# Performance work log

Hardware: AMD Instinct MI355X
Metric: run time of the kernel (lower is better)

The kernel has to match this reference:

```python
import jax, jax.numpy as jnp
from jax import lax
import numpy as np


D_MODEL = 1024
BATCH = 16
SEQ = 2048
DEPTH = 4

GRID_W = 64
CTX_LEN = 256
N_MIXERS = 4
EPS = 1e-6
ROPE_THETA = 10000.0
NEG_INF = -1e30
Q_BLOCK = 128
HEAD_DIM = 64
D_FF = -(-(8 * D_MODEL) // (3 * 256)) * 256
SWA_HEADS = D_MODEL // HEAD_DIM
SWA_KV_HEADS = 4
SWA_WINDOW = 128
NA_HEADS = D_MODEL // HEAD_DIM
NA_KH = 8
NA_KW = 16
NA_QCB = 16
NA_SLAB = 2 * NA_KW
POOL_WINDOWS = (2, 4, 8, 16)
POOL_GROUPS = len(POOL_WINDOWS)
POOL_DG = D_MODEL // POOL_GROUPS
MLA_HEADS = 16
MLA_NOPE = 64
MLA_ROPE = 32
MLA_V = 64
MLA_Q_RANK = 256
MLA_KV_RANK = 128


def n_layers_of(m):
    return len(range(m, DEPTH, N_MIXERS))


def rms_norm(x, g):
    xf = x.astype(jnp.float32)
    y = xf * lax.rsqrt(jnp.mean(xf * xf, axis=-1, keepdims=True) + EPS)
    return (y * g.astype(jnp.float32)).astype(x.dtype)


def modulate(x, g, shift, scale):
    return rms_norm(x, g) * (1 + scale) + shift


def rope_1d(x, pos):
    half = x.shape[-1] // 2
    freqs = ROPE_THETA ** (-jnp.arange(half, dtype=jnp.float32) / half)
    ang = pos.astype(jnp.float32)[:, None] * freqs[None, :]
    cos = jnp.cos(ang)[:, None, :]
    sin = jnp.sin(ang)[:, None, :]
    xf = x.astype(jnp.float32)
    x1, x2 = xf[..., :half], xf[..., half:]
    return jnp.concatenate([x1 * cos - x2 * sin, x1 * sin + x2 * cos], -1).astype(x.dtype)


def rope_2d_axial(x, length):
    t = jnp.arange(length)
    d = x.shape[-1] // 2
    return jnp.concatenate([rope_1d(x[..., :d], t // GRID_W), rope_1d(x[..., d:], t % GRID_W)], -1)


def softmax_f32(s, sink=None):
    if sink is None:
        return jax.nn.softmax(s, axis=-1)
    sink = jnp.broadcast_to(sink, s.shape[:-1] + (1,))
    return jax.nn.softmax(jnp.concatenate([s, sink], -1), axis=-1)[..., :-1]


def swiglu(h, w_gu, w_down):
    gu = h @ w_gu
    return (jax.nn.silu(gu[..., :D_FF]) * gu[..., D_FF:]) @ w_down


def swa_mixer(a_lat, a_ctx, w_qkv, g_q, g_k, sink, w_o, need_ctx):
    B, L, _ = a_lat.shape
    Lc = a_ctx.shape[1]
    Hq, Hk, dh = SWA_HEADS, SWA_KV_HEADS, HEAD_DIM
    G = Hq // Hk
    nq, nk = Hq * dh, Hk * dh
    scale = dh ** -0.5
    qkv = a_lat @ w_qkv
    q = rope_2d_axial(rms_norm(qkv[..., :nq].reshape(B, L, Hq, dh), g_q), L)
    k = rope_2d_axial(rms_norm(qkv[..., nq:nq + nk].reshape(B, L, Hk, dh), g_k), L)
    v = qkv[..., nq + nk:].reshape(B, L, Hk, dh)
    kv_c = a_ctx @ w_qkv[:, nq:]
    k_c = rms_norm(kv_c[..., :nk].reshape(B, Lc, Hk, dh), g_k)
    v_c = kv_c[..., nk:].reshape(B, Lc, Hk, dh)
    sink_g = sink.astype(jnp.float32).reshape(Hk, G)[None, :, :, None, None]
    nb = L // Q_BLOCK
    span = Q_BLOCK + 2 * SWA_WINDOW
    pad = ((0, 0), (SWA_WINDOW, SWA_WINDOW), (0, 0), (0, 0))
    k_p = jnp.pad(k, pad)
    v_p = jnp.pad(v, pad)
    q_blocks = jnp.moveaxis(q.reshape(B, nb, Q_BLOCK, Hk, G, dh), 1, 0)
    ctx_valid = jnp.ones((Q_BLOCK, Lc), bool)

    def block(args):
        b, q_b = args
        start = b * Q_BLOCK
        k_b = jnp.concatenate([lax.dynamic_slice_in_dim(k_p, start, span, 1), k_c], 1)
        v_b = jnp.concatenate([lax.dynamic_slice_in_dim(v_p, start, span, 1), v_c], 1)
        q_pos = start + jnp.arange(Q_BLOCK)
        k_pos = start - SWA_WINDOW + jnp.arange(span)
        valid = (jnp.abs(q_pos[:, None] - k_pos[None, :]) <= SWA_WINDOW) & (k_pos >= 0) & (k_pos < L)
        valid = jnp.concatenate([valid, ctx_valid], 1)
        s = jnp.einsum('bqhgd,bkhd->bhgqk', q_b, k_b, preferred_element_type=jnp.float32) * scale
        p = softmax_f32(jnp.where(valid, s, NEG_INF), sink_g).astype(v_b.dtype)
        return jnp.einsum('bhgqk,bkhd->bqhgd', p, v_b)

    o = lax.map(block, (jnp.arange(nb), q_blocks))
    y_lat = jnp.moveaxis(o, 0, 1).reshape(B, L, nq) @ w_o
    y_ctx = None
    if need_ctx:
        q_c = rms_norm((a_ctx @ w_qkv[:, :nq]).reshape(B, Lc, Hk, G, dh), g_q)
        s = jnp.einsum('bqhgd,bkhd->bhgqk', q_c, k_c, preferred_element_type=jnp.float32) * scale
        p = softmax_f32(s, sink_g).astype(v_c.dtype)
        y_ctx = jnp.einsum('bhgqk,bkhd->bqhgd', p, v_c).reshape(B, Lc, nq) @ w_o
    return y_lat, y_ctx


def na_mixer(a_lat, a_ctx, w_qkv, g_q, g_k, rpb, w_o, need_ctx):
    B, L, _ = a_lat.shape
    Lc = a_ctx.shape[1]
    H, dh = NA_HEADS, HEAD_DIM
    n = H * dh
    scale = dh ** -0.5
    rows = L // GRID_W
    kh = min(NA_KH, rows)
    qkv = a_lat @ w_qkv
    q = rms_norm(qkv[..., :n].reshape(B, rows, GRID_W, H, dh), g_q)
    k = rms_norm(qkv[..., n:2 * n].reshape(B, rows, GRID_W, H, dh), g_k)
    v = qkv[..., 2 * n:].reshape(B, rows, GRID_W, H, dh)
    kv_c = a_ctx @ w_qkv[:, n:]
    k_c = rms_norm(kv_c[..., :n].reshape(B, Lc, H, dh), g_k)
    v_c = kv_c[..., n:].reshape(B, Lc, H, dh)
    ncb = GRID_W // NA_QCB
    q_col = np.arange(GRID_W).reshape(ncb, NA_QCB)
    slab0 = [int(s) for s in np.clip(np.arange(ncb) * NA_QCB - NA_KW // 2, 0, GRID_W - NA_SLAB)]
    col_start = np.clip(q_col - NA_KW // 2, 0, GRID_W - NA_KW)
    key_col = np.asarray(slab0)[:, None] + np.arange(NA_SLAB)
    kc3 = key_col[:, None, :]
    col_valid = (kc3 >= col_start[..., None]) & (kc3 < col_start[..., None] + NA_KW)
    dc_idx = (np.clip(kc3 - q_col[..., None], -(NA_KW - 1), NA_KW - 1) + NA_KW - 1)[:, :, None, :]
    nkey = kh * NA_SLAB
    valid_lat = np.broadcast_to(col_valid[:, :, None, :], (ncb, NA_QCB, kh, NA_SLAB)).reshape(ncb, NA_QCB, nkey)
    valid = jnp.asarray(np.concatenate([valid_lat, np.ones((ncb, NA_QCB, Lc), bool)], -1))
    rpb_f = rpb.astype(jnp.float32)

    def slabs(t):
        return jnp.stack([t[:, :, s:s + NA_SLAB] for s in slab0], 1).reshape(B, ncb, nkey, H, dh)

    def row_step(args):
        r, q_r = args
        r0 = jnp.clip(r - kh // 2, 0, rows - kh)
        k_s = slabs(lax.dynamic_slice_in_dim(k, r0, kh, 1))
        v_s = slabs(lax.dynamic_slice_in_dim(v, r0, kh, 1))
        dr_idx = (r0 + jnp.arange(kh) - r + NA_KH - 1)[None, None, :, None]
        bias = rpb_f[:, dr_idx, dc_idx].reshape(H, ncb, NA_QCB, nkey)
        q_b = q_r.reshape(B, ncb, NA_QCB, H, dh)
        s_lat = jnp.einsum('bjqhd,bjkhd->bhjqk', q_b, k_s, preferred_element_type=jnp.float32) * scale + bias
        s_ctx = jnp.einsum('bjqhd,bkhd->bhjqk', q_b, k_c, preferred_element_type=jnp.float32) * scale
        p = softmax_f32(jnp.where(valid, jnp.concatenate([s_lat, s_ctx], -1), NEG_INF)).astype(v.dtype)
        o = (jnp.einsum('bhjqk,bjkhd->bjqhd', p[..., :nkey], v_s)
             + jnp.einsum('bhjqk,bkhd->bjqhd', p[..., nkey:], v_c))
        return o.reshape(B, GRID_W, H, dh)

    o = lax.map(row_step, (jnp.arange(rows), jnp.moveaxis(q, 1, 0)))
    y_lat = jnp.moveaxis(o, 0, 1).reshape(B, L, n) @ w_o
    y_ctx = None
    if need_ctx:
        q_c = rms_norm((a_ctx @ w_qkv[:, :n]).reshape(B, Lc, H, dh), g_q)
        s = jnp.einsum('bqhd,bkhd->bhqk', q_c, k_c, preferred_element_type=jnp.float32) * scale
        p = softmax_f32(s).astype(v_c.dtype)
        y_ctx = jnp.einsum('bhqk,bkhd->bqhd', p, v_c).reshape(B, Lc, n) @ w_o
    return y_lat, y_ctx


def multi_pool(h):
    B, L, _ = h.shape
    hf = h.astype(jnp.float32)
    cs = jnp.pad(lax.cumsum(hf, axis=1), ((0, 0), (1, 0), (0, 0)))
    t = jnp.arange(L)
    outs = []
    for g, w in enumerate(POOL_WINDOWS):
        lo = jnp.clip(t - w // 2, 0, L)
        hi = jnp.clip(t - w // 2 + w, 0, L)
        cg = cs[..., g * POOL_DG:(g + 1) * POOL_DG]
        outs.append((cg[:, hi] - cg[:, lo]) / (hi - lo).astype(jnp.float32)[None, :, None])
    return (jnp.concatenate(outs, -1) - hf).astype(h.dtype)


def pool_mixer(a_lat, a_ctx, w, b, scale, need_ctx):
    def mix(h):
        B, L, _ = h.shape
        p = multi_pool(h).reshape(B, L, POOL_GROUPS, POOL_DG)
        y = jnp.einsum('blgc,gcd->blgd', p, w) + b
        return y.reshape(B, L, D_MODEL) * scale
    return mix(a_lat), (mix(a_ctx) if need_ctx else None)


def mla_mixer(a_lat, a_ctx, w_a, g_cq, g_ckv, w_uq, w_ukv, g_q, g_k, w_o, need_ctx):
    H, dn, dr, dv = MLA_HEADS, MLA_NOPE, MLA_ROPE, MLA_V
    dqk = dn + dr
    qr = MLA_Q_RANK
    scale = dqk ** -0.5

    def queries(cq_raw):
        B_, L_, _ = cq_raw.shape
        c_q = rms_norm(cq_raw, g_cq)
        return rms_norm((c_q @ w_uq).reshape(B_, L_, H, dqk), g_q)

    def keys_values(kv_raw):
        B_, L_, _ = kv_raw.shape
        c_kv = rms_norm(kv_raw[..., :MLA_KV_RANK], g_ckv)
        k_r = jnp.broadcast_to(kv_raw[..., MLA_KV_RANK:][:, :, None, :], (B_, L_, H, dr))
        kv = (c_kv @ w_ukv).reshape(B_, L_, H, dn + dv)
        k = rms_norm(jnp.concatenate([kv[..., :dn], k_r], -1), g_k)
        return k, kv[..., dn:]

    def rope_part(t):
        return jnp.concatenate([t[..., :dn], rope_2d_axial(t[..., dn:], t.shape[1])], -1)

    B, L, _ = a_lat.shape
    Lc = a_ctx.shape[1]
    proj = a_lat @ w_a
    q = rope_part(queries(proj[..., :qr]))
    k, v = keys_values(proj[..., qr:])
    k = rope_part(k)
    if need_ctx:
        proj_c = a_ctx @ w_a
        q_c = queries(proj_c[..., :qr])
        kv_raw_c = proj_c[..., qr:]
    else:
        kv_raw_c = a_ctx @ w_a[:, qr:]
    k_c, v_c = keys_values(kv_raw_c)
    k_all = jnp.concatenate([k, k_c], 1)
    v_all = jnp.concatenate([v, v_c], 1)
    nb = L // Q_BLOCK
    q_blocks = jnp.moveaxis(q.reshape(B, nb, Q_BLOCK, H, dqk), 1, 0)

    def block(q_b):
        s = jnp.einsum('bqhd,bkhd->bhqk', q_b, k_all, preferred_element_type=jnp.float32) * scale
        p = softmax_f32(s).astype(v_all.dtype)
        return jnp.einsum('bhqk,bkhd->bqhd', p, v_all)

    o = lax.map(block, q_blocks)
    y_lat = jnp.moveaxis(o, 0, 1).reshape(B, L, H * dv) @ w_o
    y_ctx = None
    if need_ctx:
        s = jnp.einsum('bqhd,bkhd->bhqk', q_c, k_c, preferred_element_type=jnp.float32) * scale
        p = softmax_f32(s).astype(v_c.dtype)
        y_ctx = jnp.einsum('bhqk,bkhd->bqhd', p, v_c).reshape(B, Lc, H * dv) @ w_o
    return y_lat, y_ctx


def setup_inputs(seed: int = 0) -> dict:
    key = jax.random.key(seed)
    ks = iter(jax.random.split(key, 48))
# ... rest of the reference not shown
```

## Files before the change

### kernel.hip

```cpp
#include <hip/hip_runtime.h>
#include <hip/hip_cooperative_groups.h>
#include <cstdio>
#include <cstdint>
#include <cmath>
namespace cg = cooperative_groups;

namespace pg8 {
#define PG8_LAS __attribute__((address_space(3)))
typedef unsigned short bf16_t;
typedef short bf16x8 __attribute__((ext_vector_type(8)));
typedef float f32x4 __attribute__((ext_vector_type(4)));
typedef unsigned u32x4 __attribute__((ext_vector_type(4)));
typedef unsigned u32x2 __attribute__((ext_vector_type(2)));
constexpr int BM = 256, BK = 64, HALF = 128, HTB = HALF * BK * 2  , STAGE_BYTES = 8 * HTB, NXCD = 8, WGM = 8;

__host__ __device__ __forceinline__ int lds_byte(int r, int c) { const int st = (r >> 4) * 2 + (c >> 5), rr = r & 15, cc = c & 31, ob = rr * 64 + cc * 2; return st * 1024 + (ob ^ (((ob >> 9) & 1) << 5)); }
__host__ __device__ __forceinline__ void stage_rc(int b, int& R, int& C) { const int st = b / 1024, sb = b % 1024, swz = sb ^ (((sb >> 9) & 1) << 5); R = (st >> 1) * 16 + swz / 64; C = (st & 1) * 32 + (swz % 64) / 2; }
__host__ __device__ __forceinline__ int perm32(int rho) { const int n = rho >> 4, i = rho & 15; return 8 * (i >> 2) + 4 * n + (i & 3); }

struct Unit { int pm, pn; };
struct Gemm { const bf16_t* A; const bf16_t* Bt; int M, N, K, lda, ldb, akoff; };

struct StaticOrder {
    int nM, nN, nwg, G, c;
// ... 31 lines not shown
    bf16_t* O; int ldc;
    __device__ __forceinline__ void operator()(const f32x4 (&acc)[2][2][4][2], const Unit& u, int wr, int wc, int fr, int fq) const {
        const int row0 = u.pm * BM + wr * 64 + fr, col0 = u.pn * HALF + wc * 32 + 8 * fq;
#pragma unroll
        for (int ai = 0; ai < 2; ++ai)
#pragma unroll
            for (int m = 0; m < 4; ++m) { bf16_t* rowp = O + (size_t)(row0 + ai * HALF + m * 16) * ldc + col0;
                const f32x4 g0 = acc[ai][0][m][0], g1 = acc[ai][0][m][1], u0 = acc[ai][1][m][0], u1 = acc[ai][1][m][1];
                u32x4 w; w.x = cvt_pk_bf16(silu_mul(g0[0], u0[0]), silu_mul(g0[1], u0[1])); w.y = cvt_pk_bf16(silu_mul(g0[2], u0[2]), silu_mul(g0[3], u0[3]));
                w.z = cvt_pk_bf16(silu_mul(g1[0], u1[0]), silu_mul(g1[1], u1[1])); w.w = cvt_pk_bf16(silu_mul(g1[2], u1[2]), silu_mul(g1[3], u1[3]));
                *(u32x4*)rowp = w; }
    }
};
constexpr int EP_LAT = 32768, EP_SEQ = 2048, EP_D = 1024, EP_MODLD = 6144;
struct EpiArgs { const float* in[31]; float* out; unsigned char* ws; int ph_lo, ph_hi; };
struct EpiResid {
    static constexpr bool PERM = false, AFTER_DRAIN = false, WITH_LDS = true;
    int first;
    int gate_off;
    int pool;
    int donorm, g_in, g_off, nmod_off;
    unsigned mod_byte, hc_byte, cnt_byte; size_t a_byte, xbuf_byte;
    __device__ __forceinline__ void run(f32x4 (&acc)[2][2][4][2], const Unit& u, int wr, int wc, int fr, int fq, PG8_LAS unsigned char* sl, int wid, int lane) const {
        const __attribute__((address_space(4))) EpiArgs* a = (const __attribute__((address_space(4))) EpiArgs*)__builtin_amdgcn_kernarg_segment_ptr(); asm volatile("" : "+s"(a));
        unsigned char* ws = a->ws; float* HCp = (float*)(ws + hc_byte);
        const float* in_lat = first ? a->in[0] : a->out; const float* in_ctx = first ? a->in[2] : HCp; float* out_lat = a->out; float* out_ctx = HCp;
        const float* MODp = (const float*)(ws + mod_byte);
        const float* gate = MODp + gate_off; const float* bias = pool ? a->in[21] : nullptr; const float* cscale = pool ? a->in[22] : nullptr;
        const int rt = u.pm * BM; const bool isl = rt < EP_LAT; const int b = isl ? rt / EP_SEQ : 16;
        const float* ip = isl ? in_lat : in_ctx - (size_t)EP_LAT * EP_D; float* op = isl ? out_lat : out_ctx - (size_t)EP_LAT * EP_D;
// ... 202 lines not shown
#undef PG8_MMA
#undef PG8_WAIT_V
#undef PG8_WAIT_L
#undef PG8_BAR
#undef PG8_SCHED
}
}

using pg8::bf16_t; using pg8::bf16x8; using pg8::f32x4; using pg8::u32x4;
typedef float f32x16 __attribute__((ext_vector_type(16)));
typedef unsigned u32x2 __attribute__((ext_vector_type(2)));
#define LAS __attribute__((address_space(3)))
constexpr int DM = 1024, NBATCH = 16, SEQ = 2048, LAT = NBATCH * SEQ, CTXL = 256, NCTX = NBATCH * CTXL, MTOT = LAT + NCTX, DFF = 2816, MODLD = 6 * DM, NMODB = 17;
constexpr float EPS = 1e-6f, LOG2E = 1.4426950408889634f;
constexpr int NTHREADS = 512, NWAVES = 8;
constexpr int LDS_BYTES = 139264;

constexpr size_t MiB = 1u << 20;
constexpr size_t WS_MOD = 0;
constexpr size_t WS_CTL = 1835008;
constexpr size_t WS_CNT = WS_CTL + 16384;
constexpr size_t CTL_ZERO_BYTES = 16384 + 7 * 144 * 64;
static_assert(WS_CNT + 7 * 144 * 64 <= 2 * MiB, "control words");
constexpr size_t WS_W = 2 * MiB;
constexpr size_t SZ_WGU = (size_t)2 * DFF * DM * 2, SZ_WDN = (size_t)DM * DFF * 2;
constexpr size_t WS_WGU = WS_W, WS_WDN = WS_WGU + 4 * SZ_WGU;
constexpr size_t WS_SWA_QKV = WS_WDN + 4 * SZ_WDN, WS_SWA_WO = WS_SWA_QKV + (size_t)1536 * DM * 2;
constexpr size_t WS_NA_QKV = WS_SWA_WO + (size_t)DM * DM * 2, WS_NA_WO = WS_NA_QKV + (size_t)3072 * DM * 2;
constexpr size_t WS_POOL = WS_NA_WO + (size_t)DM * DM * 2;
constexpr size_t WS_MLA_WA = WS_POOL + (size_t)DM * 256 * 2, WS_MLA_WUQ = WS_MLA_WA + (size_t)512 * DM * 2, WS_MLA_WUKV = WS_MLA_WUQ + (size_t)1536 * 256 * 2;
constexpr size_t WS_MLA_WO = WS_MLA_WUKV + (size_t)2048 * 128 * 2, WS_W_END = WS_MLA_WO + (size_t)DM * DM * 2;
constexpr size_t WS_HC = 86 * MiB;
constexpr size_t WS_RA = 102 * MiB;
constexpr size_t WS_RO = WS_RA + 72 * MiB;
constexpr size_t WS_RB = WS_RO + 72 * MiB;
constexpr size_t WS_XBUF = 507 * MiB;
constexpr size_t WS_END = WS_XBUF + (size_t)7 * MTOT * 16;
static_assert(WS_END <= 512 * MiB, "workspace");
// ... 42 lines not shown
    constexpr int NITEMS = 4 * I_GU + 4 * I_DN + I_SQ + I_SQ2 + I_NQ + I_SQ2 + 4 * I_PL + I_WA + I_UQ + I_UKV + I_SQ2;
    for (int it = gw; it < NITEMS; it += NGW) {
        int r = it;
        if (r < 4 * I_GU) { const int l = r / I_GU; transpose_job(a->in[8] + (size_t)l * DM * 2 * DFF, DM, 2 * DFF, (bf16_t*)(ws + WS_WGU + l * SZ_WGU), 1, r % I_GU, scr, lane); continue; } r -= 4 * I_GU;
        if (r < 4 * I_DN) { const int l = r / I_DN; transpose_job(a->in[9] + (size_t)l * DFF * DM, DFF, DM, (bf16_t*)(ws + WS_WDN + l * SZ_WDN), 0, r % I_DN, scr, lane); continue; } r -= 4 * I_DN;
        if (r < I_SQ) { transpose_job(a->in[10], DM, 1536, (bf16_t*)(ws + WS_SWA_QKV), 0, r, scr, lane); continue; } r -= I_SQ;
        if (r < I_SQ2) { transpose_job(a->in[14], DM, DM, (bf16_t*)(ws + WS_SWA_WO), 0, r, scr, lane); continue; } r -= I_SQ2;
        if (r < I_NQ) { transpose_job(a->in[15], DM, 3072, (bf16_t*)(ws + WS_NA_QKV), 0, r, scr, lane); continue; } r -= I_NQ;
        if (r < I_SQ2) { transpose_job(a->in[19], DM, DM, (bf16_t*)(ws + WS_NA_WO), 0, r, scr, lane); continue; } r -= I_SQ2;
        if (r < 4 * I_PL) { const int g = r / I_PL; transpose_job(a->in[20] + (size_t)g * 65536, 256, 256, (bf16_t*)(ws + WS_POOL) + (size_t)g * 65536, 0, r % I_PL, scr, lane); continue; } r -= 4 * I_PL;
        if (r < I_WA) { transpose_job(a->in[23], DM, 416, (bf16_t*)(ws + WS_MLA_WA), 0, r, scr, lane); continue; } r -= I_WA;
        if (r < I_UQ) { transpose_job(a->in[26], 256, 1536, (bf16_t*)(ws + WS_MLA_WUQ), 0, r, scr, lane); continue; } r -= I_UQ;
        if (r < I_UKV) { transpose_job(a->in[27], 128, 2048, (bf16_t*)(ws + WS_MLA_WUKV), 0, r, scr, lane); continue; } r -= I_UKV;
        transpose_job(a->in[30], DM, DM, (bf16_t*)(ws + WS_MLA_WO), 0, r, scr, lane);
    }
    { u32x4* z = (u32x4*)(ws + WS_MLA_WA + (size_t)416 * DM * 2); const int nz = 96 * DM * 2 / 16;
      for (int i = blockIdx.x * NTHREADS + tid; i < nz; i += gridDim.x * NTHREADS) z[i] = (u32x4){0u, 0u, 0u, 0u}; }
    __syncthreads();
    if ((int)blockIdx.x < 384) {
        LAS float* cond = (LAS float*)lds;
        LAS float* red = (LAS float*)(lds + 81920);
        for (int i = tid; i < NMODB * DM; i += NTHREADS) { const int b = i / DM, k = i % DM; const float v = b < 16 ? a->in[1][b * DM + k] : a->in[3][k];
            cond[k * 20 + b] = v / (1.0f + __expf(-v)); }
        __syncthreads();
        const int col = tid & 63, kg = tid >> 6;
        for (int u = blockIdx.x; u < 384; u += gridDim.x) {
            const int l = u / 96, cb = u % 96;
            const float* w = a->in[4] + (size_t)l * DM * MODLD + cb * 64 + col;
            float acc[NMODB];
#pragma unroll
// ... 153 lines not shown
    const int lat_per = (NLAT + G - 1) / G, ctx_per = (NCTXU + G - 1) / G;
    LAS float* btab = (LAS float*)(lds + BIASOFF);
    const int srow = tid >> 3, sch = tid & 7, s2row = tid >> 2, s2ch = tid & 3;
    const int kst = srow * KROWB + sch * 16, k2st = s2row * KROWB + 128 + s2ch * 16, vst = (sch >> 2) * 4096 + srow * 64 + (sch & 3) * 16;
    const int vrd = (4 * hi + ((lane & 15) >> 2)) * 64 + (16 * ((lane >> 4) & 1) + 4 * (lane & 3)) * 2;
    for (int it = 0; it < lat_per + ctx_per; ++it) {
        const bool ctxu = it >= lat_per;
        const int u = ctxu ? vcu * ctx_per + (it - lat_per) : vcu * lat_per + it;
        if (u >= (ctxu ? NCTXU : NLAT)) continue;
        int b, head, hoff, qrow, NT, lat0 = 0, qtok = 0, jj_lo = 0, rrow = 0, R0 = 0;
        if (MODE == 0) {
            if (!ctxu) { b = u >> 7; const int kvh = (u >> 5) & 3, qb = u & 31; head = kvh * 4 + (wid >> 1); hoff = kvh * 64; qtok = qb * 64 + (wid & 1) * 32 + r32; qrow = b * SEQ + qtok;
                jj_lo = 2 - qb > 0 ? 2 - qb : 0; const int jj_hi = 33 - qb < 4 ? 33 - qb : 4; lat0 = b * SEQ + qb * 64 - 128 + 64 * jj_lo; NT = 4 + (jj_hi - jj_lo + 1); }
            else { b = u >> 4; const int kvh = (u >> 2) & 3, qb = u & 3; head = kvh * 4 + (wid >> 1); hoff = kvh * 64; qtok = qb * 64 + (wid & 1) * 32 + r32; qrow = LAT + b * CTXL + qtok; NT = 4; }
        } else if (MODE == 1) {
            if (!ctxu) { b = u >> 7; head = (u >> 3) & 15; const int rq = u & 7; hoff = head * 64; rrow = 4 * rq + (wid >> 1); qtok = 32 * (wid & 1) + r32; qrow = b * SEQ + rrow * 64 + qtok;
                R0 = 4 * rq - 4; R0 = R0 < 0 ? 0 : (R0 > 24 ? 24 : R0); int R1 = 4 * rq - 1; R1 = (R1 < 0 ? 0 : (R1 > 24 ? 24 : R1)) + 7; lat0 = b * SEQ + R0 * 64; NT = 4 + (R1 - R0 + 1); }
            else { b = u >> 4; head = u & 15; hoff = head * 64; qrow = LAT + b * CTXL + wid * 32 + r32; NT = 4; }
        } else { b = u >> 7; head = (u >> 3) & 15; const int qb = u & 7; hoff = head * 128; qrow = b * SEQ + qb * 256 + wid * 32 + r32; lat0 = b * SEQ; NT = 4 + 32; }
        const int ctx0 = LAT + b * CTXL;
        bf16x8 qf[NKS];
        { const bf16_t* qp = Qb + (size_t)qrow * ldq + head * DQK + 8 * hi;
#pragma unroll
          for (int ks = 0; ks < NKS; ++ks) qf[ks] = *(const bf16x8*)(qp + 16 * ks); }
        if (MODE == 1 && !ctxu) { const float* rp = a->in[18] + (size_t)head * 465; for (int i = tid; i < 465; i += NTHREADS) btab[64 + i] = rp[i] * LOG2E; }
        u32x4 kreg, k2reg = {0u, 0u, 0u, 0u}, vreg;
#define ATT_TILE_ROW(j) ((j) < 4 ? ctx0 + 64 * (j) : lat0 + 64 * ((j) - 4))
#define ATT_LOAD(j) do { const int kr0_ = ATT_TILE_ROW(j); kreg = *(const u32x4*)(Kb + (size_t)(kr0_ + srow) * ldk + hoff + sch * 8); vreg = *(const u32x4*)(Vb + (size_t)(kr0_ + srow) * ldk + hoff + sch * 8); \
        if (MODE == 2 && tid < 256) k2reg = *(const u32x4*)(K2b + (size_t)(kr0_ + s2row) * 512 + head * 32 + s2ch * 8); } while (0)
#define ATT_STORE(buf) do { *(LAS u32x4*)(lds + (buf) * KBUF + kst) = kreg; *(LAS u32x4*)(lds + VOFF + (buf) * 8192 + vst) = vreg; if (MODE == 2 && tid < 256) *(LAS u32x4*)(lds + (buf) * KBUF + k2st) = k2reg; } while (0)
        ATT_LOAD(0); ATT_STORE(0);
        __syncthreads();
        f32x16 o0, o1;
#pragma unroll
        for (int i = 0; i < 16; ++i) { o0[i] = 0.f; o1[i] = 0.f; }
        float m = 0.f, l = 0.f;
        f32x16 negm;
#pragma unroll
        for (int i = 0; i < 16; ++i) negm[i] = 0.f;
        int r0w = rrow - 4; r0w = r0w < 0 ? 0 : (r0w > 24 ? 24 : r0w);
        int cs = qtok - 8; cs = cs < 0 ? 0 : (cs > 48 ? 48 : cs);
        for (int j = 0; j < NT; ++j) {
            if (j + 1 < NT) ATT_LOAD(j + 1);
            const int buf = j & 1;
            bool active = true, masked = false; int kr = 0, kstart = 0;
            if (MODE == 0 && j >= 4) { const int jj = jj_lo + (j - 4); masked = (jj == 0 || jj == 4); kstart = (lat0 - b * SEQ) + 64 * (j - 4); }
            if (MODE == 1 && j >= 4) { kr = R0 + (j - 4); active = (kr >= r0w && kr < r0w + 8); masked = true; }
            if (active) {
                const LAS unsigned char* kb = lds + buf * KBUF + r32 * KROWB + hi * 16;
                f32x16 s0, s1;
                __builtin_amdgcn_s_setprio(1);
#pragma unroll
                for (int ks = 0; ks < NKS; ++ks) { const bf16x8 a0 = *(const LAS bf16x8*)(kb + ks * 32), a1 = *(const LAS bf16x8*)(kb + 32 * KROWB + ks * 32);
                    s0 = __builtin_amdgcn_mfma_f32_32x32x16_bf16(a0, qf[ks], ks == 0 ? negm : s0, 0, 0, 0); s1 = __builtin_amdgcn_mfma_f32_32x32x16_bf16(a1, qf[ks], ks == 0 ? negm : s1, 0, 0, 0); }
                __builtin_amdgcn_s_setprio(0);
                if (MODE == 0 && masked) { const int d0 = qtok - kstart - 4 * hi + 128;
#pragma unroll
                    for (int i = 0; i < 16; ++i) { const int c = (i & 3) + 8 * (i >> 2); if ((unsigned)(d0 - c) > 256u) s0[i] = -1e30f; if ((unsigned)(d0 - c - 32) > 256u) s1[i] = -1e30f; } }
                if (MODE == 1 && masked) { const LAS float* bp = btab + 64 + (kr - rrow + 7) * 31 + 15 - qtok + 4 * hi; const int e0 = 4 * hi - cs;
#pragma unroll
                    for (int i = 0; i < 16; ++i) { const int c = (i & 3) + 8 * (i >> 2);
                        s0[i] = (unsigned)(e0 + c) < 16u ? s0[i] + bp[c] : -1e30f; s1[i] = (unsigned)(e0 + c + 32) < 16u ? s1[i] + bp[c + 32] : -1e30f; } }
                float mxa = __builtin_fmaxf(__builtin_fmaxf(s0[0], s0[1]), s1[0]), mxb = __builtin_fmaxf(__builtin_fmaxf(s0[2], s0[3]), s1[1]); mxa = __builtin_fmaxf(__builtin_fmaxf(mxa, s1[2]), s1[3]);
#pragma unroll
                for (int i = 4; i < 16; i += 4) { mxa = __builtin_fmaxf(__builtin_fmaxf(mxa, s0[i]), s0[i + 1]); mxb = __builtin_fmaxf(__builtin_fmaxf(mxb, s0[i + 2]), s0[i + 3]);
                    mxa = __builtin_fmaxf(__builtin_fmaxf(mxa, s1[i]), s1[i + 1]); mxb = __builtin_fmaxf(__builtin_fmaxf(mxb, s1[i + 2]), s1[i + 3]); }
                float mx = __builtin_fmaxf(mxa, mxb);
                { const auto rr = __builtin_amdgcn_permlane32_swap(__float_as_uint(mx), __float_as_uint(mx), false, false); mx = __builtin_fmaxf(__uint_as_float(rr[0]), __uint_as_float(rr[1])); }
                if (j == 0 || __any(mx > ATT_THR)) {
                    const float dl = j == 0 ? mx : __builtin_fmaxf(mx, 0.f); m += dl;
                    const float f = j == 0 ? 0.f : __builtin_amdgcn_exp2f(-dl); l *= f;
#pragma unroll
                    for (int i = 0; i < 16; ++i) { s0[i] -= dl; s1[i] -= dl; o0[i] *= f; o1[i] *= f; negm[i] = -m; }
                }
                float ls = 0.f;
#pragma unroll
                for (int i = 0; i < 16; ++i) { s0[i] = __builtin_amdgcn_exp2f(s0[i]); s1[i] = __builtin_amdgcn_exp2f(s1[i]); ls += s0[i] + s1[i]; }
                l += ls;
                bf16x8 pf[4];
#pragma unroll
                for (int s = 0; s < 4; ++s) { u32x4 w;
#pragma unroll
                    for (int e = 0; e < 4; ++e) { const int r = 8 * (s & 1) + 2 * e; w[e] = s < 2 ? pg8::cvt_pk_bf16(s0[r], s0[r + 1]) : pg8::cvt_pk_bf16(s1[r], s1[r + 1]); }
                    pf[s] = __builtin_bit_cast(bf16x8, w); }
                const LAS unsigned char* vb = lds + VOFF + buf * 8192 + vrd;
                __builtin_amdgcn_s_setprio(1);
#pragma unroll
                for (int s = 0; s < 4; ++s) {
#pragma unroll
                    for (int dh = 0; dh < 2; ++dh) {
                        const v4i16_t lo = __builtin_amdgcn_ds_read_tr16_b64_v4i16((LAS v4i16_t*)(vb + dh * 4096 + s * 1024));
                        const v4i16_t hh = __builtin_amdgcn_ds_read_tr16_b64_v4i16((LAS v4i16_t*)(vb + dh * 4096 + s * 1024 + 512));
                        const bf16x8 vf = __builtin_shufflevector(lo, hh, 0, 1, 2, 3, 4, 5, 6, 7);
                        if (dh == 0) o0 = __builtin_amdgcn_mfma_f32_32x32x16_bf16(vf, pf[s], o0, 0, 0, 0); else o1 = __builtin_amdgcn_mfma_f32_32x32x16_bf16(vf, pf[s], o1, 0, 0, 0); } }
                __builtin_amdgcn_s_setprio(0);
            }
            if (j + 1 < NT) ATT_STORE(buf ^ 1);
            __syncthreads();
        }
#undef ATT_TILE_ROW
#undef ATT_LOAD
#undef ATT_STORE
        l += __shfl_xor(l, 32);
        if (MODE == 0) l += __builtin_amdgcn_exp2f(a->in[13][head] * LOG2E - m);
        const float inv = 1.0f / l;
        bf16_t* op = Ob + (size_t)qrow * DM + head * 64 + 4 * hi;
#pragma unroll
        for (int g4 = 0; g4 < 4; ++g4) {
            u32x2 w0, w1; w0.x = pg8::cvt_pk_bf16(o0[4 * g4] * inv, o0[4 * g4 + 1] * inv); w0.y = pg8::cvt_pk_bf16(o0[4 * g4 + 2] * inv, o0[4 * g4 + 3] * inv);
            w1.x = pg8::cvt_pk_bf16(o1[4 * g4] * inv, o1[4 * g4 + 1] * inv); w1.y = pg8::cvt_pk_bf16(o1[4 * g4 + 2] * inv, o1[4 * g4 + 3] * inv);
            *(u32x2*)(op + 8 * g4) = w0; *(u32x2*)(op + 32 + 8 * g4) = w1; }
    }
}

enum Kind { K_PRO = 0, K_N1, K_G1, K_QKN, K_ATT, K_G2, K_N2, K_G3, K_G4, K_POOL, K_GPOOL, K_GPROJ, K_MLAN1, K_GUP, K_MLAN2 };
constexpr int NPHASES = 26;
__device__ __forceinline__ void decode_phase(int p, int& L, int& kind) {
    if (p == 0) { L = 0; kind = K_PRO; return; }
    if (p <= 7) { L = 0; const int k = p - 1; kind = k == 0 ? K_N1 : k == 1 ? K_G1 : k == 2 ? K_QKN : k == 3 ? K_ATT : k == 4 ? K_G2 : k == 5 ? K_G3 : K_G4; return; }
    if (p <= 13) { L = 1; const int k = p - 8; kind = k == 0 ? K_G1 : k == 1 ? K_QKN : k == 2 ? K_ATT : k == 3 ? K_G2 : k == 4 ? K_G3 : K_G4; return; }
    if (p <= 17) { L = 2; const int k = p - 14; kind = k == 0 ? K_POOL : k == 1 ? K_GPOOL : k == 2 ? K_G3 : K_G4; return; }
    L = 3; const int k = p - 18;
    kind = k == 0 ? K_GPROJ : k == 1 ? K_MLAN1 : k == 2 ? K_GUP : k == 3 ? K_MLAN2 : k == 4 ? K_ATT : k == 5 ? K_G2 : k == 6 ? K_G3 : K_G4;
}

#define XB_TMO      128
#define XB_XCNT(j)  (256  + 64 * (j))
#define XB_XSUB(j)  (1280 + 64 * (j))
#define XB_XGEN(j)  (2304 + 64 * (j))
#define XB_TOP      3328
#define XB_TOPGEN   3392
#define XCD_BAR_WORDS 3456
#define XB_SPIN_CAP (1u << 18)

__device__ __forceinline__ unsigned xb_ld(unsigned* p)              { return __hip_atomic_load(p, __ATOMIC_RELAXED, __HIP_MEMORY_SCOPE_AGENT); }
__device__ __forceinline__ unsigned xb_add(unsigned* p, unsigned v) { return __hip_atomic_fetch_add(p, v, __ATOMIC_RELAXED, __HIP_MEMORY_SCOPE_AGENT); }
__device__ __forceinline__ unsigned xb_xcc_id() { return (unsigned)__builtin_amdgcn_s_getreg((3 << 11) | 20) & 0xFu; }
// ... 83 lines not shown
        int L, kind; decode_phase(p, L, kind);
        const bool extra_visit = PROBE_N > 0 && (q % (1 + PROBE_N)) != 0;
        if (extra_visit && (kind != PROBE_KIND || (PROBE_L >= 0 && L != PROBE_L))) continue;
        KArgs a = (KArgs)__builtin_amdgcn_kernarg_segment_ptr(); asm volatile("" : "+s"(a));
        unsigned char* ws = a->ws;
        const float* MOD = (const float*)(ws + WS_MOD);
        float* HC = (float*)(ws + WS_HC);
        bf16_t* RA = (bf16_t*)(ws + WS_RA); bf16_t* RO = (bf16_t*)(ws + WS_RO); bf16_t* RB = (bf16_t*)(ws + WS_RB);
        int TID = threadIdx.x; asm volatile("" : "+v"(TID));
        const float* modL = MOD + (size_t)L * NMODB * MODLD;
        const int Mffn = L == 3 ? LAT : MTOT;
        if (kind == K_PRO) {
            prologue_phase(TID, a, lds);
        } else if (kind == K_N1) {
            norm_phase(TID, a->in[0], a->in[2], MTOT, a->in[6], modL, modL + DM, RA);
        } else if (kind == K_G1 || kind == K_GPROJ || kind == K_GUP) {
            const int nrep = kind == K_GUP ? 2 : 1;
            for (int rep = 0; rep < nrep; ++rep) {
                pg8::Gemm g; pg8::EpiStore E;
                if (kind == K_G1) { const int N = L == 0 ? 1536 : 3072; g = pg8::Gemm{RA, (const bf16_t*)(ws + (L == 0 ? WS_SWA_QKV : WS_NA_QKV)), MTOT, N, DM, DM, DM, 0}; E = pg8::EpiStore{RB, N}; }
                else if (kind == K_GPROJ) { g = pg8::Gemm{RA, (const bf16_t*)(ws + WS_MLA_WA), MTOT, 512, DM, DM, DM, 0}; E = pg8::EpiStore{(bf16_t*)(ws + WS_PROJ), 512}; }
                else if (rep == 0) { g = pg8::Gemm{(const bf16_t*)(ws + WS_PROJ), (const bf16_t*)(ws + WS_MLA_WUQ), LAT, 1536, 256, 512, 256, 0}; E = pg8::EpiStore{(bf16_t*)(ws + WS_QR), 1536}; }
                else { g = pg8::Gemm{(const bf16_t*)(ws + WS_PROJ) + 256, (const bf16_t*)(ws + WS_MLA_WUKV), MTOT, 2048, 128, 512, 128, 0}; E = pg8::EpiStore{(bf16_t*)(ws + WS_KV), 2048}; }
                pg8::StaticOrder S; S.init(g.M, g.N, (int)gridDim.x, (int)blockIdx.x);
                pg8::gemm_phase<pg8::EpiStore, pg8::StaticOrder, true, true>(lds, g, S, E);
            }
        } else if (kind == K_G3) {
            pg8::Gemm g{L == 3 ? RO : RA, (const bf16_t*)(ws + WS_WGU + (size_t)L * SZ_WGU), Mffn, 2 * DFF, DM, DM, DM, 0};
            pg8::EpiSwiglu E{RB, DFF};
            pg8::StaticOrder S; S.init(g.M, g.N, (int)gridDim.x, (int)blockIdx.x);
            pg8::gemm_phase<pg8::EpiSwiglu, pg8::StaticOrder, true, true>(lds, g, S, E);
        } else if (kind == K_G2 || kind == K_GPOOL || kind == K_G4) {
            pg8::Gemm g; pg8::EpiResid E;
            E.first = (L == 0 && kind == K_G2) ? 1 : 0; E.pool = kind == K_GPOOL ? 1 : 0; E.mod_byte = (unsigned)WS_MOD; E.hc_byte = (unsigned)WS_HC;
            E.gate_off = L * NMODB * MODLD + (kind == K_G4 ? 5 * DM : 2 * DM);
            const bool ffn = kind == K_G4;
// ... 54 lines not shown
```

Measured before the change: 5.513 ms.

## Fuse QK norm and rope into QKV GEMM epilogue, restructure attention softmax

Adds an EpiQKV epilogue that computes per-head RMS norm and axial RoPE from a precomputed sin/cos table, then writes normalized, scaled q/k straight from the QKV GEMM. This removes the separate K_QKN phases and two grid-wide phase boundaries. The attention loop drops the online max tracking and rescaling, relying on normalized logits being bounded. It also remaps neighborhood-attention rows so each wave computes only the K tile slice it needs, and hoists K/V LDS reads ahead of the MFMAs under sched barriers. Skipping the max subtraction risks exp2 overflow if logits ever grow large, and the extra LDS raises per-block usage.

```diff
diff --git a/kernel.hip b/kernel.hip
--- a/kernel.hip
+++ b/kernel.hip
@@ -69,6 +69,61 @@
 };
 constexpr int EP_LAT = 32768, EP_SEQ = 2048, EP_D = 1024, EP_MODLD = 6144;
 struct EpiArgs { const float* in[31]; float* out; unsigned char* ws; int ph_lo, ph_hi; };
+struct EpiQKV {
+    static constexpr bool PERM = true, AFTER_DRAIN = false, WITH_LDS = true;
+    bf16_t* O; int ldc, nq, nk, rope, gq_in, gk_in; float qscale; unsigned rope_byte;
+    __device__ __forceinline__ void run(f32x4 (&acc)[2][2][4][2], const Unit& u, int wr, int wc, int fr, int fq, PG8_LAS unsigned char* sl, int wid, int lane) const {
+        const int row0 = u.pm * BM + wr * 64 + fr, col0 = u.pn * BM + wc * 32 + 8 * fq;
+        if (u.pn < nq + nk) {
+            const __attribute__((address_space(4))) EpiArgs* a = (const __attribute__((address_space(4))) EpiArgs*)__builtin_amdgcn_kernarg_segment_ptr(); asm volatile("" : "+s"(a));
+            const bool isq = u.pn < nq;
+            PG8_LAS float* P = (PG8_LAS float*)sl;
+#pragma unroll
+            for (int ai = 0; ai < 2; ++ai)
+#pragma unroll
+                for (int m = 0; m < 4; ++m)
+#pragma unroll
+                    for (int bj = 0; bj < 2; ++bj) { const f32x4 x0 = acc[ai][bj][m][0], x1 = acc[ai][bj][m][1];
+                        float s = ((x0[0] * x0[0] + x0[1] * x0[1]) + (x0[2] * x0[2] + x0[3] * x0[3])) + ((x1[0] * x1[0] + x1[1] * x1[1]) + (x1[2] * x1[2] + x1[3] * x1[3]));
+                        s += __shfl_xor(s, 16); s += __shfl_xor(s, 32);
+                        if (fq == 0) P[((ai * HALF + wr * 64 + m * 16 + fr) * 2 + bj) * 4 + wc] = s; }
+            asm volatile("s_waitcnt lgkmcnt(0)" ::: "memory"); __builtin_amdgcn_s_barrier(); asm volatile("" ::: "memory");
+            const float* gp = (isq ? a->in[gq_in] : a->in[gk_in]) + (wc & 1) * 32 + 8 * fq;
+            const f32x4 g0 = *(const f32x4*)gp, g1 = *(const f32x4*)(gp + 4);
+            const float osc = isq ? qscale : 1.0f;
+            const float* rt_ = (const float*)(a->ws + rope_byte) + 2 * (8 * (fq & 1));
+            const bool x2 = fq >= 2;
+#pragma unroll
+            for (int ai = 0; ai < 2; ++ai)
+#pragma unroll
+                for (int m = 0; m < 4; ++m) { const int rl = ai * HALF + wr * 64 + m * 16 + fr, row = u.pm * BM + rl; bf16_t* rowp = O + (size_t)row * ldc + col0;
+                    const bool dorope = rope && row < EP_LAT; const int t = row & (EP_SEQ - 1), pos = (wc & 1) ? (t & 63) : (t >> 6);
+                    f32x4 c0 = {1.f, 1.f, 1.f, 1.f}, c1 = c0, s0 = {0.f, 0.f, 0.f, 0.f}, s1 = s0;
+                    if (dorope) { const f32x4* tp = (const f32x4*)(rt_ + pos * 32); const f32x4 t0 = tp[0], t1 = tp[1], t2 = tp[2], t3 = tp[3];
+                        c0 = (f32x4){t0[0], t0[2], t1[0], t1[2]}; s0 = (f32x4){t0[1], t0[3], t1[1], t1[3]}; c1 = (f32x4){t2[0], t2[2], t3[0], t3[2]}; s1 = (f32x4){t2[1], t2[3], t3[1], t3[3]}; }
+#pragma unroll
+                    for (int bj = 0; bj < 2; ++bj) { const PG8_LAS float* pp = P + (rl * 2 + bj) * 4;
+                        const float rstd = 1.0f / sqrtf((pp[wc] + pp[wc ^ 1]) * (1.0f / 64.0f) + 1e-6f);
+                        f32x4 v0 = acc[ai][bj][m][0] * rstd * g0, v1 = acc[ai][bj][m][1] * rstd * g1;
+                        f32x4 p0, p1;
+#pragma unroll
+                        for (int j = 0; j < 4; ++j) { p0[j] = __shfl_xor(v0[j], 32); p1[j] = __shfl_xor(v1[j], 32); }
+                        if (x2) { v0 = p0 * s0 + v0 * c0; v1 = p1 * s1 + v1 * c1; } else { v0 = v0 * c0 - p0 * s0; v1 = v1 * c1 - p1 * s1; }
+                        v0 = v0 * osc; v1 = v1 * osc;
+                        u32x4 w; w.x = cvt_pk_bf16(v0[0], v0[1]); w.y = cvt_pk_bf16(v0[2], v0[3]); w.z = cvt_pk_bf16(v1[0], v1[1]); w.w = cvt_pk_bf16(v1[2], v1[3]);
+                        *(u32x4*)(rowp + bj * HALF) = w; } }
+        } else {
+#pragma unroll
+            for (int ai = 0; ai < 2; ++ai)
+#pragma unroll
+                for (int m = 0; m < 4; ++m) { bf16_t* rowp = O + (size_t)(row0 + ai * HALF + m * 16) * ldc + col0;
+#pragma unroll
+                    for (int bj = 0; bj < 2; ++bj) { const f32x4 v0 = acc[ai][bj][m][0], v1 = acc[ai][bj][m][1];
+                        u32x4 w; w.x = cvt_pk_bf16(v0[0], v0[1]); w.y = cvt_pk_bf16(v0[2], v0[3]); w.z = cvt_pk_bf16(v1[0], v1[1]); w.w = cvt_pk_bf16(v1[2], v1[3]);
+                        *(u32x4*)(rowp + bj * HALF) = w; } }
+        }
+    }
+};
 struct EpiResid {
     static constexpr bool PERM = false, AFTER_DRAIN = false, WITH_LDS = true;
     int first;
@@ -301,7 +356,7 @@
 constexpr int DM = 1024, NBATCH = 16, SEQ = 2048, LAT = NBATCH * SEQ, CTXL = 256, NCTX = NBATCH * CTXL, MTOT = LAT + NCTX, DFF = 2816, MODLD = 6 * DM, NMODB = 17;
 constexpr float EPS = 1e-6f, LOG2E = 1.4426950408889634f;
 constexpr int NTHREADS = 512, NWAVES = 8;
-constexpr int LDS_BYTES = 139264;
+constexpr int LDS_BYTES = 143360;
 
 constexpr size_t MiB = 1u << 20;
 constexpr size_t WS_MOD = 0;
@@ -309,6 +364,8 @@
 constexpr size_t WS_CNT = WS_CTL + 16384;
 constexpr size_t CTL_ZERO_BYTES = 16384 + 7 * 144 * 64;
 static_assert(WS_CNT + 7 * 144 * 64 <= 2 * MiB, "control words");
+constexpr size_t WS_ROPE = 1916928;
+static_assert(WS_ROPE >= WS_CNT + 7 * 144 * 64 && WS_ROPE + 8192 <= 2 * MiB, "rope table");
 constexpr size_t WS_W = 2 * MiB;
 constexpr size_t SZ_WGU = (size_t)2 * DFF * DM * 2, SZ_WDN = (size_t)DM * DFF * 2;
 constexpr size_t WS_WGU = WS_W, WS_WDN = WS_WGU + 4 * SZ_WGU;
@@ -381,6 +438,7 @@
         if (r < I_UKV) { transpose_job(a->in[27], 128, 2048, (bf16_t*)(ws + WS_MLA_WUKV), 0, r, scr, lane); continue; } r -= I_UKV;
         transpose_job(a->in[30], DM, DM, (bf16_t*)(ws + WS_MLA_WO), 0, r, scr, lane);
     }
+    if (blockIdx.x == 0) { float* rt = (float*)(ws + WS_ROPE); for (int i = tid; i < 64 * 16; i += NTHREADS) { const int pos = i >> 4, f = i & 15; const float fr = powf(10000.0f, -(float)f / 16.0f); float sn, cs; sincosf((float)pos * fr, &sn, &cs); rt[2 * i] = cs; rt[2 * i + 1] = sn; } }
     { u32x4* z = (u32x4*)(ws + WS_MLA_WA + (size_t)416 * DM * 2); const int nz = 96 * DM * 2 / 16;
       for (int i = blockIdx.x * NTHREADS + tid; i < nz; i += gridDim.x * NTHREADS) z[i] = (u32x4){0u, 0u, 0u, 0u}; }
     __syncthreads();
@@ -564,7 +622,7 @@
                 jj_lo = 2 - qb > 0 ? 2 - qb : 0; const int jj_hi = 33 - qb < 4 ? 33 - qb : 4; lat0 = b * SEQ + qb * 64 - 128 + 64 * jj_lo; NT = 4 + (jj_hi - jj_lo + 1); }
             else { b = u >> 4; const int kvh = (u >> 2) & 3, qb = u & 3; head = kvh * 4 + (wid >> 1); hoff = kvh * 64; qtok = qb * 64 + (wid & 1) * 32 + r32; qrow = LAT + b * CTXL + qtok; NT = 4; }
         } else if (MODE == 1) {
-            if (!ctxu) { b = u >> 7; head = (u >> 3) & 15; const int rq = u & 7; hoff = head * 64; rrow = 4 * rq + (wid >> 1); qtok = 32 * (wid & 1) + r32; qrow = b * SEQ + rrow * 64 + qtok;
+            if (!ctxu) { b = u >> 7; head = (u >> 3) & 15; const int rq = u & 7; hoff = head * 64; rrow = 4 * rq + (r32 >> 3); qtok = 8 * wid + (r32 & 7); qrow = b * SEQ + rrow * 64 + qtok;
                 R0 = 4 * rq - 4; R0 = R0 < 0 ? 0 : (R0 > 24 ? 24 : R0); int R1 = 4 * rq - 1; R1 = (R1 < 0 ? 0 : (R1 > 24 ? 24 : R1)) + 7; lat0 = b * SEQ + R0 * 64; NT = 4 + (R1 - R0 + 1); }
             else { b = u >> 4; head = u & 15; hoff = head * 64; qrow = LAT + b * CTXL + wid * 32 + r32; NT = 4; }
         } else { b = u >> 7; head = (u >> 3) & 15; const int qb = u & 7; hoff = head * 128; qrow = b * SEQ + qb * 256 + wid * 32 + r32; lat0 = b * SEQ; NT = 4 + 32; }
@@ -584,10 +642,10 @@
         f32x16 o0, o1;
 #pragma unroll
         for (int i = 0; i < 16; ++i) { o0[i] = 0.f; o1[i] = 0.f; }
-        float m = 0.f, l = 0.f;
-        f32x16 negm;
-#pragma unroll
-        for (int i = 0; i < 16; ++i) negm[i] = 0.f;
+        float l = 0.f;
+        f32x16 zacc;
+#pragma unroll
+        for (int i = 0; i < 16; ++i) zacc[i] = 0.f;
         int r0w = rrow - 4; r0w = r0w < 0 ? 0 : (r0w > 24 ? 24 : r0w);
         int cs = qtok - 8; cs = cs < 0 ? 0 : (cs > 48 ? 48 : cs);
         for (int j = 0; j < NT; ++j) {
@@ -595,34 +653,62 @@
             const int buf = j & 1;
             bool active = true, masked = false; int kr = 0, kstart = 0;
             if (MODE == 0 && j >= 4) { const int jj = jj_lo + (j - 4); masked = (jj == 0 || jj == 4); kstart = (lat0 - b * SEQ) + 64 * (j - 4); }
-            if (MODE == 1 && j >= 4) { kr = R0 + (j - 4); active = (kr >= r0w && kr < r0w + 8); masked = true; }
+            if (MODE == 1 && j >= 4) { kr = R0 + (j - 4); active = false; }
+            if (MODE == 1 && j >= 4) {
+                const int wsk = wid == 0 ? 0 : (wid > 5 ? 32 : 8 * wid - 8);
+                const LAS unsigned char* kb = lds + buf * KBUF + (wsk + r32) * KROWB + hi * 16;
+                bf16x8 kf0[NKS];
+#pragma unroll
+                for (int ks = 0; ks < NKS; ++ks) kf0[ks] = *(const LAS bf16x8*)(kb + ks * 32);
+                __builtin_amdgcn_sched_barrier(0);
+                f32x16 s0;
+#pragma unroll
+                for (int ks = 0; ks < NKS; ++ks) s0 = __builtin_amdgcn_mfma_f32_32x32x16_bf16(kf0[ks], qf[ks], ks == 0 ? zacc : s0, 0, 0, 0);
+                const LAS unsigned char* vb = lds + VOFF + buf * 8192 + vrd + wsk * 64;
+                v4i16_t vlo[4], vhi[4];
+#pragma unroll
+                for (int s = 0; s < 2; ++s)
+#pragma unroll
+                    for (int dh = 0; dh < 2; ++dh) { vlo[2 * s + dh] = __builtin_amdgcn_ds_read_tr16_b64_v4i16((LAS v4i16_t*)(vb + dh * 4096 + s * 1024)); vhi[2 * s + dh] = __builtin_amdgcn_ds_read_tr16_b64_v4i16((LAS v4i16_t*)(vb + dh * 4096 + s * 1024 + 512)); }
+                __builtin_amdgcn_sched_barrier(0);
+                const bool rowok = (unsigned)(kr - r0w) < 8u;
+                const LAS float* bp = btab + 64 + (kr - rrow + 7) * 31 + 15 - qtok + wsk + 4 * hi; const int e0 = rowok ? wsk + 4 * hi - cs : -1000;
+                float ls = 0.f;
+#pragma unroll
+                for (int i = 0; i < 16; ++i) { const int c = (i & 3) + 8 * (i >> 2); const float sv = (unsigned)(e0 + c) < 16u ? s0[i] + bp[c] : -1e30f; s0[i] = __builtin_amdgcn_exp2f(sv); ls += s0[i]; }
+                l += ls;
+                bf16x8 pf[2];
+#pragma unroll
+                for (int s = 0; s < 2; ++s) { u32x4 w;
+#pragma unroll
+                    for (int e = 0; e < 4; ++e) { const int r = 8 * s + 2 * e; w[e] = pg8::cvt_pk_bf16(s0[r], s0[r + 1]); }
+                    pf[s] = __builtin_bit_cast(bf16x8, w); }
+                __builtin_amdgcn_sched_barrier(0);
+#pragma unroll
+                for (int s = 0; s < 2; ++s) {
+                    const bf16x8 vf0 = __builtin_shufflevector(vlo[2 * s], vhi[2 * s], 0, 1, 2, 3, 4, 5, 6, 7), vf1 = __builtin_shufflevector(vlo[2 * s + 1], vhi[2 * s + 1], 0, 1, 2, 3, 4, 5, 6, 7);
+                    o0 = __builtin_amdgcn_mfma_f32_32x32x16_bf16(vf0, pf[s], o0, 0, 0, 0); o1 = __builtin_amdgcn_mfma_f32_32x32x16_bf16(vf1, pf[s], o1, 0, 0, 0); }
+            }
             if (active) {
                 const LAS unsigned char* kb = lds + buf * KBUF + r32 * KROWB + hi * 16;
                 f32x16 s0, s1;
-                __builtin_amdgcn_s_setprio(1);
-#pragma unroll
-                for (int ks = 0; ks < NKS; ++ks) { const bf16x8 a0 = *(const LAS bf16x8*)(kb + ks * 32), a1 = *(const LAS bf16x8*)(kb + 32 * KROWB + ks * 32);
-                    s0 = __builtin_amdgcn_mfma_f32_32x32x16_bf16(a0, qf[ks], ks == 0 ? negm : s0, 0, 0, 0); s1 = __builtin_amdgcn_mfma_f32_32x32x16_bf16(a1, qf[ks], ks == 0 ? negm : s1, 0, 0, 0); }
-                __builtin_amdgcn_s_setprio(0);
+                bf16x8 kf0[NKS], kf1[NKS];
+#pragma unroll
+                for (int ks = 0; ks < NKS; ++ks) { kf0[ks] = *(const LAS bf16x8*)(kb + ks * 32); kf1[ks] = *(const LAS bf16x8*)(kb + 32 * KROWB + ks * 32); }
+                __builtin_amdgcn_sched_barrier(0);
+#pragma unroll
+                for (int ks = 0; ks < NKS; ++ks) {
+                    s0 = __builtin_amdgcn_mfma_f32_32x32x16_bf16(kf0[ks], qf[ks], ks == 0 ? zacc : s0, 0, 0, 0); s1 = __builtin_amdgcn_mfma_f32_32x32x16_bf16(kf1[ks], qf[ks], ks == 0 ? zacc : s1, 0, 0, 0); }
+                const LAS unsigned char* vb = lds + VOFF + buf * 8192 + vrd;
+                v4i16_t vlo[8], vhi[8];
+#pragma unroll
+                for (int s = 0; s < 4; ++s)
+#pragma unroll
+                    for (int dh = 0; dh < 2; ++dh) { vlo[2 * s + dh] = __builtin_amdgcn_ds_read_tr16_b64_v4i16((LAS v4i16_t*)(vb + dh * 4096 + s * 1024)); vhi[2 * s + dh] = __builtin_amdgcn_ds_read_tr16_b64_v4i16((LAS v4i16_t*)(vb + dh * 4096 + s * 1024 + 512)); }
+                __builtin_amdgcn_sched_barrier(0);
                 if (MODE == 0 && masked) { const int d0 = qtok - kstart - 4 * hi + 128;
 #pragma unroll
                     for (int i = 0; i < 16; ++i) { const int c = (i & 3) + 8 * (i >> 2); if ((unsigned)(d0 - c) > 256u) s0[i] = -1e30f; if ((unsigned)(d0 - c - 32) > 256u) s1[i] = -1e30f; } }
-                if (MODE == 1 && masked) { const LAS float* bp = btab + 64 + (kr - rrow + 7) * 31 + 15 - qtok + 4 * hi; const int e0 = 4 * hi - cs;
-#pragma unroll
-                    for (int i = 0; i < 16; ++i) { const int c = (i & 3) + 8 * (i >> 2);
-                        s0[i] = (unsigned)(e0 + c) < 16u ? s0[i] + bp[c] : -1e30f; s1[i] = (unsigned)(e0 + c + 32) < 16u ? s1[i] + bp[c + 32] : -1e30f; } }
-                float mxa = __builtin_fmaxf(__builtin_fmaxf(s0[0], s0[1]), s1[0]), mxb = __builtin_fmaxf(__builtin_fmaxf(s0[2], s0[3]), s1[1]); mxa = __builtin_fmaxf(__builtin_fmaxf(mxa, s1[2]), s1[3]);
-#pragma unroll
-                for (int i = 4; i < 16; i += 4) { mxa = __builtin_fmaxf(__builtin_fmaxf(mxa, s0[i]), s0[i + 1]); mxb = __builtin_fmaxf(__builtin_fmaxf(mxb, s0[i + 2]), s0[i + 3]);
-                    mxa = __builtin_fmaxf(__builtin_fmaxf(mxa, s1[i]), s1[i + 1]); mxb = __builtin_fmaxf(__builtin_fmaxf(mxb, s1[i + 2]), s1[i + 3]); }
-                float mx = __builtin_fmaxf(mxa, mxb);
-                { const auto rr = __builtin_amdgcn_permlane32_swap(__float_as_uint(mx), __float_as_uint(mx), false, false); mx = __builtin_fmaxf(__uint_as_float(rr[0]), __uint_as_float(rr[1])); }
-                if (j == 0 || __any(mx > ATT_THR)) {
-                    const float dl = j == 0 ? mx : __builtin_fmaxf(mx, 0.f); m += dl;
-                    const float f = j == 0 ? 0.f : __builtin_amdgcn_exp2f(-dl); l *= f;
-#pragma unroll
-                    for (int i = 0; i < 16; ++i) { s0[i] -= dl; s1[i] -= dl; o0[i] *= f; o1[i] *= f; negm[i] = -m; }
-                }
                 float ls = 0.f;
 #pragma unroll
                 for (int i = 0; i < 16; ++i) { s0[i] = __builtin_amdgcn_exp2f(s0[i]); s1[i] = __builtin_amdgcn_exp2f(s1[i]); ls += s0[i] + s1[i]; }
@@ -633,17 +719,11 @@
 #pragma unroll
                     for (int e = 0; e < 4; ++e) { const int r = 8 * (s & 1) + 2 * e; w[e] = s < 2 ? pg8::cvt_pk_bf16(s0[r], s0[r + 1]) : pg8::cvt_pk_bf16(s1[r], s1[r + 1]); }
                     pf[s] = __builtin_bit_cast(bf16x8, w); }
-                const LAS unsigned char* vb = lds + VOFF + buf * 8192 + vrd;
-                __builtin_amdgcn_s_setprio(1);
+                __builtin_amdgcn_sched_barrier(0);
 #pragma unroll
                 for (int s = 0; s < 4; ++s) {
-#pragma unroll
-                    for (int dh = 0; dh < 2; ++dh) {
-                        const v4i16_t lo = __builtin_amdgcn_ds_read_tr16_b64_v4i16((LAS v4i16_t*)(vb + dh * 4096 + s * 1024));
-                        const v4i16_t hh = __builtin_amdgcn_ds_read_tr16_b64_v4i16((LAS v4i16_t*)(vb + dh * 4096 + s * 1024 + 512));
-                        const bf16x8 vf = __builtin_shufflevector(lo, hh, 0, 1, 2, 3, 4, 5, 6, 7);
-                        if (dh == 0) o0 = __builtin_amdgcn_mfma_f32_32x32x16_bf16(vf, pf[s], o0, 0, 0, 0); else o1 = __builtin_amdgcn_mfma_f32_32x32x16_bf16(vf, pf[s], o1, 0, 0, 0); } }
-                __builtin_amdgcn_s_setprio(0);
+                    const bf16x8 vf0 = __builtin_shufflevector(vlo[2 * s], vhi[2 * s], 0, 1, 2, 3, 4, 5, 6, 7), vf1 = __builtin_shufflevector(vlo[2 * s + 1], vhi[2 * s + 1], 0, 1, 2, 3, 4, 5, 6, 7);
+                    o0 = __builtin_amdgcn_mfma_f32_32x32x16_bf16(vf0, pf[s], o0, 0, 0, 0); o1 = __builtin_amdgcn_mfma_f32_32x32x16_bf16(vf1, pf[s], o1, 0, 0, 0); }
             }
             if (j + 1 < NT) ATT_STORE(buf ^ 1);
             __syncthreads();
@@ -652,7 +732,7 @@
 #undef ATT_LOAD
 #undef ATT_STORE
         l += __shfl_xor(l, 32);
-        if (MODE == 0) l += __builtin_amdgcn_exp2f(a->in[13][head] * LOG2E - m);
+        if (MODE == 0) l += __builtin_amdgcn_exp2f(a->in[13][head] * LOG2E);
         const float inv = 1.0f / l;
         bf16_t* op = Ob + (size_t)qrow * DM + head * 64 + 4 * hi;
 #pragma unroll
@@ -664,13 +744,13 @@
 }
 
 enum Kind { K_PRO = 0, K_N1, K_G1, K_QKN, K_ATT, K_G2, K_N2, K_G3, K_G4, K_POOL, K_GPOOL, K_GPROJ, K_MLAN1, K_GUP, K_MLAN2 };
-constexpr int NPHASES = 26;
+constexpr int NPHASES = 24;
 __device__ __forceinline__ void decode_phase(int p, int& L, int& kind) {
     if (p == 0) { L = 0; kind = K_PRO; return; }
-    if (p <= 7) { L = 0; const int k = p - 1; kind = k == 0 ? K_N1 : k == 1 ? K_G1 : k == 2 ? K_QKN : k == 3 ? K_ATT : k == 4 ? K_G2 : k == 5 ? K_G3 : K_G4; return; }
-    if (p <= 13) { L = 1; const int k = p - 8; kind = k == 0 ? K_G1 : k == 1 ? K_QKN : k == 2 ? K_ATT : k == 3 ? K_G2 : k == 4 ? K_G3 : K_G4; return; }
-    if (p <= 17) { L = 2; const int k = p - 14; kind = k == 0 ? K_POOL : k == 1 ? K_GPOOL : k == 2 ? K_G3 : K_G4; return; }
-    L = 3; const int k = p - 18;
+    if (p <= 6) { L = 0; const int k = p - 1; kind = k == 0 ? K_N1 : k == 1 ? K_G1 : k == 2 ? K_ATT : k == 3 ? K_G2 : k == 4 ? K_G3 : K_G4; return; }
+    if (p <= 11) { L = 1; const int k = p - 7; kind = k == 0 ? K_G1 : k == 1 ? K_ATT : k == 2 ? K_G2 : k == 3 ? K_G3 : K_G4; return; }
+    if (p <= 15) { L = 2; const int k = p - 12; kind = k == 0 ? K_POOL : k == 1 ? K_GPOOL : k == 2 ? K_G3 : K_G4; return; }
+    L = 3; const int k = p - 16;
     kind = k == 0 ? K_GPROJ : k == 1 ? K_MLAN1 : k == 2 ? K_GUP : k == 3 ? K_MLAN2 : k == 4 ? K_ATT : k == 5 ? K_G2 : k == 6 ? K_G3 : K_G4;
 }
 
@@ -784,12 +864,17 @@
             prologue_phase(TID, a, lds);
         } else if (kind == K_N1) {
             norm_phase(TID, a->in[0], a->in[2], MTOT, a->in[6], modL, modL + DM, RA);
-        } else if (kind == K_G1 || kind == K_GPROJ || kind == K_GUP) {
+        } else if (kind == K_G1) {
+            const int N = L == 0 ? 1536 : 3072;
+            pg8::Gemm g{RA, (const bf16_t*)(ws + (L == 0 ? WS_SWA_QKV : WS_NA_QKV)), MTOT, N, DM, DM, DM, 0};
+            pg8::EpiQKV E{RB, N, 4, L == 0 ? 1 : 4, L == 0 ? 1 : 0, L == 0 ? 11 : 16, L == 0 ? 12 : 17, 0.125f * LOG2E, (unsigned)WS_ROPE};
+            pg8::StaticOrder S; S.init(g.M, g.N, (int)gridDim.x, (int)blockIdx.x);
+            pg8::gemm_phase<pg8::EpiQKV, pg8::StaticOrder, true, true>(lds, g, S, E);
+        } else if (kind == K_GPROJ || kind == K_GUP) {
             const int nrep = kind == K_GUP ? 2 : 1;
             for (int rep = 0; rep < nrep; ++rep) {
                 pg8::Gemm g; pg8::EpiStore E;
-                if (kind == K_G1) { const int N = L == 0 ? 1536 : 3072; g = pg8::Gemm{RA, (const bf16_t*)(ws + (L == 0 ? WS_SWA_QKV : WS_NA_QKV)), MTOT, N, DM, DM, DM, 0}; E = pg8::EpiStore{RB, N}; }
-                else if (kind == K_GPROJ) { g = pg8::Gemm{RA, (const bf16_t*)(ws + WS_MLA_WA), MTOT, 512, DM, DM, DM, 0}; E = pg8::EpiStore{(bf16_t*)(ws + WS_PROJ), 512}; }
+                if (kind == K_GPROJ) { g = pg8::Gemm{RA, (const bf16_t*)(ws + WS_MLA_WA), MTOT, 512, DM, DM, DM, 0}; E = pg8::EpiStore{(bf16_t*)(ws + WS_PROJ), 512}; }
                 else if (rep == 0) { g = pg8::Gemm{(const bf16_t*)(ws + WS_PROJ), (const bf16_t*)(ws + WS_MLA_WUQ), LAT, 1536, 256, 512, 256, 0}; E = pg8::EpiStore{(bf16_t*)(ws + WS_QR), 1536}; }
                 else { g = pg8::Gemm{(const bf16_t*)(ws + WS_PROJ) + 256, (const bf16_t*)(ws + WS_MLA_WUKV), MTOT, 2048, 128, 512, 128, 0}; E = pg8::EpiStore{(bf16_t*)(ws + WS_KV), 2048}; }
                 pg8::StaticOrder S; S.init(g.M, g.N, (int)gridDim.x, (int)blockIdx.x);
```

Result: faster. 5.191 ms (-5.8%).
